# Kernel optimization log

Measured on AMD Instinct MI355X. Metric: run time of the kernel, lower is better.

The kernel has to match this reference:

```python
"""Hybrid autoregressive decoder layer with parallel head groups (Hymba-style).

One pre-norm layer. The token-mixing width D_MIX = D_MODEL is split into two head
groups that read the same RMS-normalised input through ONE combined input
projection: a chunked gated linear attention (GLA) group with a low-rank
data-dependent decay, and a MoBA block-sparse softmax attention group with
partial rotary positions. Their per-group outputs are concatenated and mixed by ONE
output projection. Then a pre-norm cross-attention into 256 memory tokens, a
pre-norm squared-ReLU MLP, and one final RMSNorm.

Inputs:  x (BATCH, SEQ, D_MODEL), mem (BATCH, N_MEM, D_MODEL), per-layer weights
         stacked on a leading DEPTH axis, final norm gain (D_MODEL,).
Output:  (BATCH, SEQ, D_MODEL)
"""
import jax
import jax.numpy as jnp
from jax import lax
import numpy as np

D_MODEL = 4096
BATCH = 4
SEQ = 4096
DEPTH = 1

EPS = 1e-6
N_MEM = 256
D_MIX = D_MODEL
GLA_HEADS = 8
GLA_DV = D_MIX // 2
GLA_DK = GLA_DV // 2
GLA_HEAD_V = GLA_DV // GLA_HEADS
GLA_GATE_RANK = 16
GLA_GATE_NORM = 16.0
GLA_CHUNK = 64
MOBA_WIDTH = D_MIX - GLA_DV
MOBA_HEAD_DIM = 128
MOBA_HEADS = MOBA_WIDTH // MOBA_HEAD_DIM
MOBA_BLOCK = 256
MOBA_TOPK = 3
MOBA_QCHUNK = 16
ROPE_THETA = 500000.0
ROPE_DIM = MOBA_HEAD_DIM // 4
CROSS_HEADS = 4
CROSS_HEAD_DIM = D_MODEL // CROSS_HEADS
D_FF = 4 * D_MODEL
IN_SIZES = (GLA_DK, GLA_DK, GLA_DV, GLA_GATE_RANK, GLA_DV, MOBA_WIDTH, MOBA_WIDTH, MOBA_WIDTH)
IN_WIDTH = 2 * GLA_DK + 2 * GLA_DV + GLA_GATE_RANK + 3 * MOBA_WIDTH


def rms_norm(x, g):
    xf = x.astype(jnp.float32)
    y = xf * lax.rsqrt(jnp.mean(xf * xf, axis=-1, keepdims=True) + EPS)
    return (y * g.astype(jnp.float32)).astype(x.dtype)


def partial_rotary(x, pos):
    half = ROPE_DIM // 2
    inv_freq = ROPE_THETA ** (-jnp.arange(0, ROPE_DIM, 2, dtype=jnp.float32) / ROPE_DIM)
    ang = pos.astype(jnp.float32)[:, None] * inv_freq[None, :]
    cos, sin = jnp.cos(ang), jnp.sin(ang)
    x1, x2, xp = x[..., :half], x[..., half:ROPE_DIM], x[..., ROPE_DIM:]
    rot = jnp.concatenate([x1 * cos - x2 * sin, x1 * sin + x2 * cos], axis=-1)
    return jnp.concatenate([rot.astype(x.dtype), xp], axis=-1)


def gla_chunked(q, k, v, g):
    B, H, S, dk = q.shape
    dv = v.shape[-1]
    C = GLA_CHUNK
    N = S // C
    f32 = jnp.float32
    out_dtype = v.dtype
    q = q.astype(f32) * (dk ** -0.5)
    k, v, g = k.astype(f32), v.astype(f32), g.astype(f32)
    q, k, g = (t.reshape(B, H, N, C, dk) for t in (q, k, g))
    v = v.reshape(B, H, N, C, dv)
    b = jnp.cumsum(g, axis=3)
    b_last = b[:, :, :, -1:, :]
    q_dec = q * jnp.exp(b)
    k_inv = k * jnp.exp(-b)
    k_end = k * jnp.exp(b_last - b)
    causal = jnp.tril(jnp.ones((C, C), dtype=bool))
    A = jnp.where(causal, jnp.einsum('bhnck,bhnsk->bhncs', q_dec, k_inv), 0.0)
    o_intra = jnp.einsum('bhncs,bhnsv->bhncv', A, v)
    dS = jnp.einsum('bhnsk,bhnsv->bhnkv', k_end, v)
    decay = jnp.exp(b_last[:, :, :, 0, :])

    def step(state, inp):
        d, ds = inp
        return state * d[..., None] + ds, state

    s0 = jnp.zeros((B, H, dk, dv), f32)
    _, s_before = lax.scan(step, s0, (jnp.moveaxis(decay, 2, 0), jnp.moveaxis(dS, 2, 0)))
    s_before = jnp.moveaxis(s_before, 0, 2)
    o_inter = jnp.einsum('bhnck,bhnkv->bhncv', q_dec, s_before)
    return (o_intra + o_inter).reshape(B, H, S, dv).astype(out_dtype)


def moba_attention(q, k, v):
    B, H, S, dh = q.shape
    L = MOBA_BLOCK
    NB = -(-S // L)
    pad = NB * L - S
    f32 = jnp.float32
    kp = jnp.pad(k, ((0, 0), (0, 0), (0, pad), (0, 0)))
    vp = jnp.pad(v, ((0, 0), (0, 0), (0, pad), (0, 0)))
    kb = kp.reshape(B, H, NB, L, dh)
    vb = vp.reshape(B, H, NB, L, dh)
    k_mean = jnp.mean(kb.astype(f32), axis=3)
    pos = jnp.arange(S)
    q_blk = pos // L
    gate = jnp.einsum('bhsd,bhnd->bhsn', q.astype(f32), k_mean)
    past = jnp.arange(NB)[None, :] < q_blk[:, None]
    gate = jnp.where(past, gate, -jnp.inf)
    topk = min(MOBA_TOPK, NB)
    _, sel = lax.top_k(gate, topk)
    sel_valid = sel < q_blk[:, None]

    QC = MOBA_QCHUNK
    NQ = S // QC
    qc = jnp.moveaxis(q.reshape(B, H, NQ, QC, dh), 2, 0)
    selc = jnp.moveaxis(sel.reshape(B, H, NQ, QC, topk), 2, 0)
    validc = jnp.moveaxis(sel_valid.reshape(B, H, NQ, QC, topk), 2, 0)
    starts = jnp.arange(NQ) * QC
    b_ix = jnp.arange(B)[:, None, None, None]
    h_ix = jnp.arange(H)[None, :, None, None]
    scale = dh ** -0.5

    def one_chunk(args):
        qq, ss, vv, start = args
        blk = start // L
        k_own = lax.dynamic_index_in_dim(kb, blk, axis=2, keepdims=False)
        v_own = lax.dynamic_index_in_dim(vb, blk, axis=2, keepdims=False)
        q_pos = start + jnp.arange(QC)
        k_pos = blk * L + jnp.arange(L)
        s_own = jnp.einsum('bhqd,bhkd->bhqk', qq, k_own).astype(f32) * scale
        s_own = jnp.where(k_pos[None, :] <= q_pos[:, None], s_own, -jnp.inf)
        k_sel = kb[b_ix, h_ix, ss]
        v_sel = vb[b_ix, h_ix, ss]
        s_sel = jnp.einsum('bhqd,bhqjkd->bhqjk', qq, k_sel).astype(f32) * scale
        s_sel = jnp.where(vv[..., None], s_sel, -jnp.inf).reshape(B, H, QC, topk * L)
        p = jax.nn.softmax(jnp.concatenate([s_own, s_sel], axis=-1), axis=-1)
        p_own = p[..., :L].astype(v.dtype)
        p_sel = p[..., L:].reshape(B, H, QC, topk, L).astype(v.dtype)
        return (jnp.einsum('bhqk,bhkd->bhqd', p_own, v_own)
                + jnp.einsum('bhqjk,bhqjkd->bhqd', p_sel, v_sel))

    o = lax.map(one_chunk, (qc, selc, validc, starts))
    return jnp.moveaxis(o, 0, 2).reshape(B, H, S, dh)


def hybrid_mixer(xn, w_in, w_gate_up, b_gate, gla_norm_g, w_out):
    B, S, _ = xn.shape
    proj = xn @ w_in
    gq, gk, gv, g_low, g_out, mq, mk, mv = jnp.split(
        proj, np.cumsum(IN_SIZES)[:-1].tolist(), axis=-1)

    def heads(t, n):
        return t.reshape(B, S, n, -1).transpose(0, 2, 1, 3)

    g_log = jax.nn.log_sigmoid((g_low @ w_gate_up + b_gate).astype(jnp.float32)) / GLA_GATE_NORM
    o_gla = gla_chunked(heads(gq, GLA_HEADS), heads(gk, GLA_HEADS),
                        heads(gv, GLA_HEADS), heads(g_log, GLA_HEADS))
    o_gla = rms_norm(o_gla.transpose(0, 2, 1, 3), gla_norm_g)
    o_gla = (o_gla * jax.nn.silu(g_out.reshape(B, S, GLA_HEADS, GLA_HEAD_V))).reshape(B, S, GLA_DV)

    pos = jnp.arange(S)
    q = partial_rotary(heads(mq, MOBA_HEADS), pos)
    k = partial_rotary(heads(mk, MOBA_HEADS), pos)
    o_moba = moba_attention(q, k, heads(mv, MOBA_HEADS))
    o_moba = o_moba.transpose(0, 2, 1, 3).reshape(B, S, MOBA_WIDTH)

    return jnp.concatenate([o_gla, o_moba], axis=-1) @ w_out


def cross_attention(hn, mem_n, w_cq, w_ck, w_cv, w_co):
    B, S, D = hn.shape
    M = mem_n.shape[1]
    q = (hn @ w_cq).reshape(B, S, CROSS_HEADS, CROSS_HEAD_DIM)
    k = (mem_n @ w_ck).reshape(B, M, CROSS_HEADS, CROSS_HEAD_DIM)
    v = (mem_n @ w_cv).reshape(B, M, CROSS_HEADS, CROSS_HEAD_DIM)
    s = jnp.einsum('bshd,bmhd->bhsm', q, k).astype(jnp.float32) * (CROSS_HEAD_DIM ** -0.5)
    p = jax.nn.softmax(s, axis=-1).astype(v.dtype)
    o = jnp.einsum('bhsm,bmhd->bshd', p, v).reshape(B, S, D)
    return o @ w_co


def squared_relu_mlp(hn, w_up, w_down):
    return jnp.square(jax.nn.relu(hn @ w_up)) @ w_down


def setup_inputs(seed: int = 0) -> dict:
    key = jax.random.key(seed)
    ks = jax.random.split(key, 20)
    f32 = jnp.float32

    def w(k, shape, fan_in):
        return jax.random.normal(k, shape, f32) * (fan_in ** -0.5)

    def gain(k, shape):
        return 1.0 + 0.02 * jax.random.normal(k, shape, f32)

    L = DEPTH
    return {
        'x': jax.random.normal(ks[0], (BATCH, SEQ, D_MODEL), f32),
        'mem': jax.random.normal(ks[1], (BATCH, N_MEM, D_MODEL), f32),
        'norm_mix_g': gain(ks[2], (L, D_MODEL)),
        'w_in': w(ks[3], (L, D_MODEL, IN_WIDTH), D_MODEL),
        'w_gate_up': w(ks[4], (L, GLA_GATE_RANK, GLA_DK), GLA_GATE_RANK),
        'b_gate': 0.1 * jax.random.normal(ks[5], (L, GLA_DK), f32),
        'gla_norm_g': gain(ks[6], (L, GLA_HEAD_V)),
        'w_out': w(ks[7], (L, D_MIX, D_MODEL), D_MIX),
        'norm_cross_g': gain(ks[8], (L, D_MODEL)),
        'norm_mem_g': gain(ks[9], (L, D_MODEL)),
        'w_cq': w(ks[10], (L, D_MODEL, D_MODEL), D_MODEL),
        'w_ck': w(ks[11], (L, D_MODEL, D_MODEL), D_MODEL),
        'w_cv': w(ks[12], (L, D_MODEL, D_MODEL), D_MODEL),
        'w_co': w(ks[13], (L, D_MODEL, D_MODEL), D_MODEL),
        'norm_mlp_g': gain(ks[14], (L, D_MODEL)),
        'w_up': w(ks[15], (L, D_MODEL, D_FF), D_MODEL),
        'w_down': w(ks[16], (L, D_FF, D_MODEL), D_FF),
        'norm_final_g': gain(ks[17], (D_MODEL,)),
    }


def reference(x, mem, norm_mix_g, w_in, w_gate_up, b_gate, gla_norm_g, w_out,
              norm_cross_g, norm_mem_g, w_cq, w_ck, w_cv, w_co,
              norm_mlp_g, w_up, w_down, norm_final_g):
    h = x
    for l in range(DEPTH):
        h = h + hybrid_mixer(rms_norm(h, norm_mix_g[l]), w_in[l], w_gate_up[l],
                             b_gate[l], gla_norm_g[l], w_out[l])
        h = h + cross_attention(rms_norm(h, norm_cross_g[l]), rms_norm(mem, norm_mem_g[l]),
                                w_cq[l], w_ck[l], w_cv[l], w_co[l])
        h = h + squared_relu_mlp(rms_norm(h, norm_mlp_g[l]), w_up[l], w_down[l])
    return rms_norm(h, norm_final_g)
```

## Files before the change

### kernel.hip

```cpp
#include <hip/hip_runtime.h>
#include <cstdio>
#include <cstdint>

#ifndef PROBE_DUP
#define PROBE_DUP 0
#define PROBE_DUP_N 1
#endif
#ifndef MK_ONE_LAUNCH
#define MK_ONE_LAUNCH 1
#endif

constexpr int BATCH = 4, SEQ = 4096, DM = 4096, T = BATCH * SEQ;
constexpr int NMEM = 256, TM = BATCH * NMEM;
constexpr int INW = 12304, IN_N = 12288, PROJ_LD = 6144;
constexpr int C_GQ = 0, C_GK = 1024, C_GV = 2048, C_GOUT = 4096;
constexpr size_t QKVH_T = (size_t)BATCH * 16 * SEQ * 128;
constexpr int DFF = 16384, U_LD = DFF + 64;
constexpr float EPS = 1e-6f;
constexpr int RQ_LD = DFF + 128;
constexpr int IN_Q0 = 6144;

constexpr size_t MiB = 1u << 20;
constexpr size_t WS_CTL = 0, CTL_ZERO_BYTES = 32768;
constexpr size_t WS_RSTDX = 1 * MiB, WS_RSTD1 = WS_RSTDX + 65536, WS_RSTD2 = WS_RSTD1 + 65536;
constexpr size_t WS_ROPEC = 1 * MiB + 262144, WS_ROPES = WS_ROPEC + 262144, WS_KMEAN = WS_ROPES + 262144;
constexpr size_t WS_GLOW = 3 * MiB, WS_PART = 4 * MiB;
constexpr size_t WS_WIN = 8 * MiB, WS_WOUT = 104 * MiB, WS_WCKV = 136 * MiB, WS_WCQ = 200 * MiB, WS_WCO = 232 * MiB, WS_WUP = 264 * MiB, WS_WDN = 392 * MiB;
constexpr size_t WS_WQK = 520 * MiB, WS_WVO = 552 * MiB, WS_KCVC = 584 * MiB, WS_MEMN = 600 * MiB, WS_HB = 608 * MiB, WS_BIG = 736 * MiB, WS_DECAY = 1252 * MiB, WS_WGLOW = 1253 * MiB, WS_END = 1254 * MiB;
constexpr size_t WS_UQ = 8 * MiB, WS_WDQ = 268 * MiB;
constexpr size_t WS_PROJ = WS_BIG, WS_QKVH = WS_BIG + 192 * MiB, WS_OMIX = WS_BIG + 384 * MiB, WS_P = WS_BIG, WS_U = WS_BIG;

#define GAS __attribute__((address_space(1)))
#define LAS __attribute__((address_space(3)))
typedef unsigned short bf16_t;
typedef short bf16x8 __attribute__((ext_vector_type(8)));
typedef short s16x4 __attribute__((ext_vector_type(4)));
typedef float f32x2 __attribute__((ext_vector_type(2)));
typedef float f32x4 __attribute__((ext_vector_type(4)));
typedef float f32x16 __attribute__((ext_vector_type(16)));
typedef unsigned u32x2 __attribute__((ext_vector_type(2)));
typedef unsigned u32x4 __attribute__((ext_vector_type(4)));
typedef int i32x4 __attribute__((ext_vector_type(4)));

__device__ __forceinline__ unsigned cvt_pk_bf16(float lo, float hi) { unsigned r; asm volatile("v_cvt_pk_bf16_f32 %0, %1, %2" : "=v"(r) : "v"(lo), "v"(hi)); return r; }
__device__ __forceinline__ float bf2f(unsigned short b) { return __uint_as_float(((unsigned)b) << 16); }
__device__ __forceinline__ float bflo(unsigned w) { return __uint_as_float(w << 16); }
__device__ __forceinline__ float bfhi(unsigned w) { return __uint_as_float(w & 0xffff0000u); }

namespace pg8 {
constexpr int BM = 256, BK = 64, HALF = 128, HTB = HALF * BK * 2, STAGE_BYTES = 8 * HTB, NXCD = 8, WGM = 8;
__host__ __device__ __forceinline__ int lds_byte(int r, int c) { const int st = (r >> 4) * 2 + (c >> 5), rr = r & 15, cc = c & 31, ob = rr * 64 + cc * 2; return st * 1024 + (ob ^ (((ob >> 9) & 1) << 5)); }
// ... 120 lines not shown
    __device__ __forceinline__ void operator()(const f32x4 (&acc)[2][2][4][2], const Unit& u, int wr, int wc, int fr, int fq) const {
        const int row0 = u.pm * BM + wr * 64 + fr, col0 = u.pn * BM + wc * 32 + 8 * fq;
        float rsv[2][4];
#pragma unroll
        for (int ai = 0; ai < 2; ++ai)
#pragma unroll
            for (int m = 0; m < 4; ++m) rsv[ai][m] = RS_LDS ? ((const LAS float*)131072)[wr * 64 + fr + ai * HALF + m * 16] : (rstd ? rstd[row0 + ai * HALF + m * 16] : 1.f);
#pragma unroll
        for (int ai = 0; ai < 2; ++ai)
#pragma unroll
            for (int m = 0; m < 4; ++m) { const int row = row0 + ai * HALF + m * 16; const float rs = rsv[ai][m]; bf16_t* rowp = O + (size_t)row * ldc + col0;
#pragma unroll
                for (int bj = 0; bj < 2; ++bj) { f32x4 v0 = acc[ai][bj][m][0] * rs, v1 = acc[ai][bj][m][1] * rs;
                    if (ACT == 1) {
#pragma unroll
                        for (int j = 0; j < 4; ++j) { const float a = fmaxf(v0[j], 0.f), b = fmaxf(v1[j], 0.f); v0[j] = a * a; v1[j] = b * b; } }
                    u32x4 w; w.x = cvt_pk_bf16(v0[0], v0[1]); w.y = cvt_pk_bf16(v0[2], v0[3]); w.z = cvt_pk_bf16(v1[0], v1[1]); w.w = cvt_pk_bf16(v1[2], v1[3]);
                    *(u32x4*)(rowp + bj * HALF) = w; } }
    }
};
struct EpiProjMoba {
    static constexpr bool PERM = true, AFTER_DRAIN = false;
    bf16_t* O; bf16_t* QH; const float* rowq; const float* cscale; const float* ropec; const float* ropes; int pn0;
    __host__ __device__ static int qk_pos(int d) {
        if (d < 32) { const int nn = d >> 4, t = d & 15; return 32 * (t >> 2) + 4 * nn + (t & 3); }
        const int e = d - 32, wc = e / 24, r = e - 24 * wc; return 32 * wc + 8 * (1 + (r >> 3)) + (r & 7); }
    __device__ __forceinline__ void operator()(const i32x4 (&acc)[2][2][4][2], const Unit& u, int wr, int wc, int fr, int fq) const {
        const int row0 = u.pm * BM + wr * 64 + fr, col0 = u.pn * BM + wc * 32 + 8 * fq, pa = u.pn + pn0;
        f32x4 cs[2][2];
#pragma unroll
        for (int bj = 0; bj < 2; ++bj) { cs[bj][0] = *(const f32x4*)(cscale + col0 + bj * HALF); cs[bj][1] = *(const f32x4*)(cscale + col0 + bj * HALF + 4); }
        const bool hm = pa >= 24, rope = hm && (pa < 40), rl = rope && (fq == 0);
        const int t3 = (pa - 24) >> 3, hp = (pa - 24) & 7;
        float rsv[2][4]; f32x4 rcb[2], rsb[2], cd = {1.f, 1.f, 1.f, 1.f}, sd = {0.f, 0.f, 0.f, 0.f};
#pragma unroll
        for (int ai = 0; ai < 2; ++ai) { rcb[ai] = cd; rsb[ai] = sd;
#pragma unroll
            for (int m = 0; m < 4; ++m) rsv[ai][m] = rowq[row0 + ai * HALF + m * 16]; }
        if (rope) { cd = *(const f32x4*)(ropec + 16 * 16 + 4 * wc); sd = *(const f32x4*)(ropes + 16 * 16 + 4 * wc);
#pragma unroll
            for (int ai = 0; ai < 2; ++ai) { const int pos = (row0 + ai * HALF) & (SEQ - 1); rcb[ai] = *(const f32x4*)(ropec + pos * 16 + 4 * wc); rsb[ai] = *(const f32x4*)(ropes + pos * 16 + 4 * wc); } }
#pragma unroll
        for (int ai = 0; ai < 2; ++ai) { f32x4 c = rcb[ai], sn = rsb[ai];
#pragma unroll
            for (int m = 0; m < 4; ++m) { const int row = row0 + ai * HALF + m * 16; const float rs = rsv[ai][m];
                bf16_t* rowp = hm ? QH + (size_t)t3 * QKVH_T + ((size_t)((row >> 12) * 16 + 2 * hp) * SEQ + (row & (SEQ - 1))) * 128 + wc * 32 + 8 * fq : O + (size_t)row * PROJ_LD + pa * BM + wc * 32 + 8 * fq;
                const size_t bjstep = hm ? (size_t)SEQ * 128 : (size_t)HALF;
#pragma unroll
                for (int bj = 0; bj < 2; ++bj) { const i32x4 a0 = acc[ai][bj][m][0], a1 = acc[ai][bj][m][1];
                    f32x4 v0 = (f32x4){(float)a0[0], (float)a0[1], (float)a0[2], (float)a0[3]} * cs[bj][0] * rs, v1 = (f32x4){(float)a1[0], (float)a1[1], (float)a1[2], (float)a1[3]} * cs[bj][1] * rs;
                    if (rope) { const f32x4 r0 = v0 * c - v1 * sn, r1 = v0 * sn + v1 * c;
#pragma unroll
                        for (int jj = 0; jj < 4; ++jj) { v0[jj] = rl ? r0[jj] : v0[jj]; v1[jj] = rl ? r1[jj] : v1[jj]; } }
                    u32x4 w; w.x = cvt_pk_bf16(v0[0], v0[1]); w.y = cvt_pk_bf16(v0[2], v0[3]); w.z = cvt_pk_bf16(v1[0], v1[1]); w.w = cvt_pk_bf16(v1[2], v1[3]);
                    *(u32x4*)(rowp + bj * bjstep) = w; }
                if (rope) { const f32x4 c2 = c * cd - sn * sd, s2 = sn * cd + c * sd; c = c2; sn = s2; } } }
    }
};
struct EpiUpI8 {
    static constexpr bool PERM = true, AFTER_DRAIN = false;
    bf16_t* O; int ldc; const float* rowq; const float* cscale;
    __device__ __forceinline__ void operator()(const i32x4 (&acc)[2][2][4][2], const Unit& u, int wr, int wc, int fr, int fq) const {
        const int row0 = u.pm * BM + wr * 64 + fr, col0 = u.pn * BM + wc * 32 + 8 * fq;
        f32x4 cs[2][2];
#pragma unroll
        for (int bj = 0; bj < 2; ++bj) { cs[bj][0] = *(const f32x4*)(cscale + col0 + bj * HALF); cs[bj][1] = *(const f32x4*)(cscale + col0 + bj * HALF + 4); }
        float rsv[2][4];
#pragma unroll
        for (int ai = 0; ai < 2; ++ai)
#pragma unroll
            for (int m = 0; m < 4; ++m) rsv[ai][m] = rowq[row0 + ai * HALF + m * 16];
#pragma unroll
        for (int ai = 0; ai < 2; ++ai)
#pragma unroll
            for (int m = 0; m < 4; ++m) { const int row = row0 + ai * HALF + m * 16; const float rs = rsv[ai][m]; bf16_t* rowp = O + (size_t)row * ldc + col0;
#pragma unroll
                for (int bj = 0; bj < 2; ++bj) { const i32x4 a0 = acc[ai][bj][m][0], a1 = acc[ai][bj][m][1];
                    f32x4 v0 = (f32x4){(float)a0[0], (float)a0[1], (float)a0[2], (float)a0[3]} * cs[bj][0] * rs, v1 = (f32x4){(float)a1[0], (float)a1[1], (float)a1[2], (float)a1[3]} * cs[bj][1] * rs;
#pragma unroll
                    for (int j = 0; j < 4; ++j) { const float a = fmaxf(v0[j], 0.f), b = fmaxf(v1[j], 0.f); v0[j] = a * a; v1[j] = b * b; }
                    u32x4 w; w.x = cvt_pk_bf16(v0[0], v0[1]); w.y = cvt_pk_bf16(v0[2], v0[3]); w.z = cvt_pk_bf16(v1[0], v1[1]); w.w = cvt_pk_bf16(v1[2], v1[3]);
                    *(u32x4*)(rowp + bj * HALF) = w; } }
    }
};
template <bool BASE_F32> struct EpiResid {
    static constexpr bool PERM = true, AFTER_DRAIN = false;
    static_assert(!BASE_F32, "the residual base is bf16 in every phase of this kernel");
    const void* base; bf16_t* hout; float* part;
    __device__ __forceinline__ void operator()(const f32x4 (&acc)[2][2][4][2], const Unit& u, int wr, int wc, int fr, int fq) const {
        const int row0 = u.pm * BM + wr * 64 + fr, col0 = u.pn * BM + wc * 32 + 8 * fq;
#pragma unroll
        for (int ai = 0; ai < 2; ++ai) {
            u32x4 bw[4][2];
#pragma unroll
            for (int m = 0; m < 4; ++m)
#pragma unroll
                for (int bj = 0; bj < 2; ++bj) bw[m][bj] = *(const u32x4*)((const bf16_t*)base + (size_t)(row0 + ai * HALF + m * 16) * DM + col0 + bj * HALF);
#pragma unroll
            for (int m = 0; m < 4; ++m) { const int row = row0 + ai * HALF + m * 16; const size_t off = (size_t)row * DM + col0; float ss = 0.f;
#pragma unroll
                for (int bj = 0; bj < 2; ++bj) { const u32x4 w = bw[m][bj];
                    const f32x4 b0 = {bflo(w.x), bfhi(w.x), bflo(w.y), bfhi(w.y)}, b1 = {bflo(w.z), bfhi(w.z), bflo(w.w), bfhi(w.w)};
                    const f32x4 o0 = b0 + acc[ai][bj][m][0], o1 = b1 + acc[ai][bj][m][1];
                    ss += ((o0[0] * o0[0] + o0[1] * o0[1]) + (o0[2] * o0[2] + o0[3] * o0[3])) + ((o1[0] * o1[0] + o1[1] * o1[1]) + (o1[2] * o1[2] + o1[3] * o1[3]));
                    u32x4 w2; w2.x = cvt_pk_bf16(o0[0], o0[1]); w2.y = cvt_pk_bf16(o0[2], o0[3]); w2.z = cvt_pk_bf16(o1[0], o1[1]); w2.w = cvt_pk_bf16(o1[2], o1[3]);
// ... 640 lines not shown
        p0_finish(b, w1, scr, lane);
    }
}
__device__ __forceinline__ float absmax8(const u32x4 (&w)[8]) { float mx = 0.f;
#pragma unroll
    for (int j = 0; j < 8; ++j) mx = fmaxf(mx, fmaxf(fmaxf(fmaxf(fabsf(bflo(w[j].x)), fabsf(bfhi(w[j].x))), fmaxf(fabsf(bflo(w[j].y)), fabsf(bfhi(w[j].y)))), fmaxf(fmaxf(fabsf(bflo(w[j].z)), fabsf(bfhi(w[j].z))), fmaxf(fabsf(bflo(w[j].w)), fabsf(bfhi(w[j].w))))));
#pragma unroll
    for (int o = 1; o < 64; o <<= 1) mx = fmaxf(mx, __shfl_xor(mx, o));
    return mx; }
__device__ __forceinline__ void quant_store8(const u32x4 (&w)[8], float inv, signed char* dst, int lane) { u32x2* qp = (u32x2*)dst + lane;
#pragma unroll
    for (int j = 0; j < 8; ++j) { const unsigned ww[4] = {w[j].x, w[j].y, w[j].z, w[j].w}; unsigned o2[2];
#pragma unroll
        for (int h2 = 0; h2 < 2; ++h2) { const int q0 = (int)rintf(bflo(ww[2 * h2]) * inv), q1 = (int)rintf(bfhi(ww[2 * h2]) * inv), q2 = (int)rintf(bflo(ww[2 * h2 + 1]) * inv), q3 = (int)rintf(bfhi(ww[2 * h2 + 1]) * inv);
            o2[h2] = (unsigned)(q0 & 255) | ((unsigned)(q1 & 255) << 8) | ((unsigned)(q2 & 255) << 16) | ((unsigned)(q3 & 255) << 24); }
        u32x2 o; o.x = o2[0]; o.y = o2[1]; qp[64 * j] = o; } }
__device__ __forceinline__ void quant_rows2(const bf16_t* s0, const bf16_t* s1, signed char* d0, signed char* d1, int lane, float& step0, float& step1) {
    const u32x4* p0 = (const u32x4*)s0 + lane; const u32x4* p1 = (const u32x4*)s1 + lane; u32x4 w0[8], w1[8];
#pragma unroll
    for (int j = 0; j < 8; ++j) { w0[j] = p0[64 * j]; w1[j] = p1[64 * j]; }
    step0 = fmaxf(absmax8(w0), 1e-30f) * (1.0f / 127.0f); step1 = fmaxf(absmax8(w1), 1e-30f) * (1.0f / 127.0f);
    quant_store8(w0, 1.0f / step0, d0, lane); quant_store8(w1, 1.0f / step1, d1, lane);
}
__device__ __forceinline__ void rot_load(u32x4 (&w)[8], const bf16_t* src, int tl) {
#pragma unroll
    for (int j = 0; j < 8; ++j) w[j] = __builtin_nontemporal_load((const u32x4*)src + j * 256 + tl);
}
template <bool CENTER>
__device__ __forceinline__ void rot_finish(const u32x4 (&w)[8], signed char* dst, LAS float* red, int tl, int half, int wv4, int lane, float& step_out, float& sum_out) {
    f32x2 pr[32];
#pragma unroll
    for (int j = 0; j < 8; ++j) { pr[4 * j] = (f32x2){bflo(w[j].x), bfhi(w[j].x)}; pr[4 * j + 1] = (f32x2){bflo(w[j].y), bfhi(w[j].y)}; pr[4 * j + 2] = (f32x2){bflo(w[j].z), bfhi(w[j].z)}; pr[4 * j + 3] = (f32x2){bflo(w[j].w), bfhi(w[j].w)}; }
#pragma unroll
    for (int i = 0; i < 32; ++i) { const float a = pr[i][0], b = pr[i][1]; pr[i] = (f32x2){a + b, a - b}; }
#pragma unroll
    for (int h = 1; h < 32; h <<= 1)
#pragma unroll
        for (int i = 0; i < 32; ++i) if (!(i & h)) { const f32x2 a = pr[i], b = pr[i + h]; pr[i] = a + b; pr[i + h] = a - b; }
    float sm = pr[0][0];
#pragma unroll
    for (int o = 1; o < 64; o <<= 1) sm += __shfl_xor(sm, o);
    float mx = 0.f;
    if (CENTER) {
        if (lane == 0) red[half * 4 + wv4] = sm;
        __syncthreads();
        sm = (red[half * 4] + red[half * 4 + 1]) + (red[half * 4 + 2] + red[half * 4 + 3]);
        pr[0][0] -= sm * (64.0f / DFF);
    }
#pragma unroll
    for (int i = 0; i < 32; ++i) mx = fmaxf(mx, fmaxf(fabsf(pr[i][0]), fabsf(pr[i][1])));
#pragma unroll
    for (int o = 1; o < 64; o <<= 1) mx = fmaxf(mx, __shfl_xor(mx, o));
    if (lane == 0) { red[16 + half * 4 + wv4] = mx; if (!CENTER) red[half * 4 + wv4] = sm; }
    __syncthreads();
    mx = fmaxf(fmaxf(red[16 + half * 4], red[16 + half * 4 + 1]), fmaxf(red[16 + half * 4 + 2], red[16 + half * 4 + 3]));
    if (!CENTER) sm = (red[half * 4] + red[half * 4 + 1]) + (red[half * 4 + 2] + red[half * 4 + 3]);
    const float step = fmaxf(mx, 1e-30f) * (1.0f / 127.0f), inv = 1.0f / step;
#pragma unroll
    for (int jj = 0; jj < 4; ++jj) { unsigned o4[4];
#pragma unroll
        for (int d = 0; d < 4; ++d) { const f32x2 a = pr[8 * jj + 2 * d] * inv, b = pr[8 * jj + 2 * d + 1] * inv;
            const int q0 = (int)rintf(a[0]), q1 = (int)rintf(a[1]), q2 = (int)rintf(b[0]), q3 = (int)rintf(b[1]);
            o4[d] = (unsigned)(q0 & 255) | ((unsigned)(q1 & 255) << 8) | ((unsigned)(q2 & 255) << 16) | ((unsigned)(q3 & 255) << 24); }
        u32x4 o; o.x = o4[0]; o.y = o4[1]; o.z = o4[2]; o.w = o4[3]; *((u32x4*)dst + jj * 256 + tl) = o; }
    step_out = step; sum_out = sm;
    __syncthreads();
}
template <bool CENTER, class Fin>
__device__ __forceinline__ void rot_rows(const bf16_t* src, size_t src_ld, signed char* dst, int row0, int n, LAS float* red, int tl, int half, int wv4, int lane, Fin fin) {
    u32x4 wa[8], wb[8]; float st, sm;
    rot_load(wa, src + (size_t)(row0 + half) * src_ld, tl);
    for (int it = 0; it < n; it += 2) {
        const int ra = row0 + 2 * it + half, rb = ra + 2;
        rot_load(wb, src + (size_t)rb * src_ld, tl);
        rot_finish<CENTER>(wa, dst + (size_t)ra * RQ_LD, red, tl, half, wv4, lane, st, sm); if (tl == 0) fin(ra, st, sm);
        if (it + 2 < n) rot_load(wa, src + (size_t)(rb + 2) * src_ld, tl);
        rot_finish<CENTER>(wb, dst + (size_t)rb * RQ_LD, red, tl, half, wv4, lane, st, sm); if (tl == 0) fin(rb, st, sm);
    }
}
struct Args { const float* in[18]; float* out; unsigned char* ws; int ph_lo, ph_hi; };
__global__ void __launch_bounds__(NWAVES * 64, 2) fwd(Args args) {
    extern __shared__ __attribute__((aligned(16))) unsigned char lds[];
    Frame F;
    F.lds = (LAS unsigned char*)lds; F.ldsg = (char*)lds;
    F.tid = threadIdx.x; F.lane = F.tid & 63; F.wave = __builtin_amdgcn_readfirstlane(F.tid >> 6);
    F.G = gridDim.x; { const int bx = blockIdx.x; F.vcu = (F.G % 8 == 0) ? (bx % 8) * (F.G / 8) + bx / 8 : bx; }
    F.ws = args.ws; F.out = args.out;
    unsigned char* ws = args.ws;
    volatile LAS unsigned* MISC = (volatile LAS unsigned*)(F.lds + MISC_OFF);
    for (int u = F.tid; u < (LDS_BYTES - LDSCTL_OFF) / 4; u += NWAVES * 64) ((LAS unsigned*)(F.lds + LDSCTL_OFF))[u] = 0u;
    __syncthreads();
    XcdBarrier bar; bar.bar = (unsigned*)(ws + WS_CTL) + CW_BAR; bar.x = 0; bar.st = nullptr;
    if (MK_ONE_LAUNCH) bar = xcd_barrier_post((unsigned*)(ws + WS_CTL) + CW_BAR, MISC + 8);
    const int lo = args.ph_lo, hi = args.ph_hi;
#ifndef PH_MASK
#define PH_MASK 0xFFFF
#endif
#define IN(k) (((PH_MASK >> (k)) & 1) && lo <= (k) && (k) < hi)
#define SEAM(k) do { if (IN(k) && IN((k) + 1)) xcd_barrier(bar); } while (0)

#define ARGP(k) (((const float* const volatile*)((const Args*)__builtin_amdgcn_kernarg_segment_ptr())->in)[k])
#define in_x ARGP(0)
#define in_mem ARGP(1)
#define g_mix ARGP(2)
#define w_in ARGP(3)
#define w_gate_up ARGP(4)
#define b_gate ARGP(5)
#define gla_norm_g ARGP(6)
#define w_out ARGP(7)
#define g_cross ARGP(8)
#define g_mem ARGP(9)
#define w_cq ARGP(10)
#define w_ck ARGP(11)
#define w_cv ARGP(12)
#define w_co ARGP(13)
#define g_mlp ARGP(14)
#define w_up ARGP(15)
#define w_down ARGP(16)
#define g_final ARGP(17)
    float* rstd_x = (float*)(ws + WS_RSTDX); float* colq = (float*)(ws + WS_RSTD1); float* rowq = (float*)(ws + WS_RSTD2);
    signed char* W_upq = (signed char*)F.out + 128 * MiB; signed char* hq = (signed char*)F.out + 192 * MiB;
    float* colq_up = (float*)(ws + WS_WGLOW + 262144); float* rowq2 = (float*)(ws + WS_WGLOW + 393216);
    signed char* uq = (signed char*)(ws + WS_UQ); signed char* Wdq = (signed char*)(ws + WS_WDQ);
    float* sw_dn = (float*)(ws + WS_WGLOW + 524288); float* cw_dn = sw_dn + 4096; float* sa_u = cw_dn + 4096; float* m_u = sa_u + T;
    signed char* xq = (signed char*)(ws + WS_OMIX); signed char* W_inq = (signed char*)(ws + WS_OMIX + 64 * MiB);
    float* ropec = (float*)(ws + WS_ROPEC); float* ropes = (float*)(ws + WS_ROPES); float* kmean = (float*)(ws + WS_KMEAN);
    float* glow = (float*)(ws + WS_GLOW); float* part = (float*)(ws + WS_PART);
    bf16_t* W_inT = (bf16_t*)(ws + WS_WIN); bf16_t* W_outT = (bf16_t*)(ws + WS_WOUT); bf16_t* W_ckvT = (bf16_t*)(ws + WS_WCKV); bf16_t* W_cqb = (bf16_t*)(ws + WS_WCQ);
    bf16_t* W_coT = (bf16_t*)(ws + WS_WCO); bf16_t* W_upT = (bf16_t*)(ws + WS_WUP); bf16_t* W_dnT = (bf16_t*)(ws + WS_WDN);
    bf16_t* WqkT = (bf16_t*)(ws + WS_WQK); bf16_t* WvoT = (bf16_t*)(ws + WS_WVO); bf16_t* kcvc = (bf16_t*)(ws + WS_KCVC); bf16_t* memn = (bf16_t*)(ws + WS_MEMN);
    bf16_t* hb = (bf16_t*)(ws + WS_HB); bf16_t* proj = (bf16_t*)(ws + WS_PROJ); bf16_t* qkvh = (bf16_t*)(ws + WS_QKVH); bf16_t* omix = (bf16_t*)(ws + WS_OMIX); bf16_t* Pm = (bf16_t*)(ws + WS_P); bf16_t* Ub = (bf16_t*)(ws + WS_U);
    bf16_t* dSt = (bf16_t*)F.out;
    float* decay = (float*)(ws + WS_DECAY); bf16_t* W_glowT = (bf16_t*)(ws + WS_WGLOW);
    const int gw = F.vcu * NWAVES + F.wave, NGW = F.G * NWAVES;

    constexpr int NQB = (IN_N - IN_Q0) / 64;
    static_assert(NQB <= 200, "P0 needs some workgroups without an int8 in-projection block");
    if (IN(0)) {
        LAS float* scr = (LAS float*)(F.lds + F.wave * 17408);
        const int bx = (int)blockIdx.x;
        if (bx < NQB) {
            const int nb = IN_Q0 / 64 + bx, src0 = (nb * 64 >= 4096) ? 16 : 0;
            { const float* wsrc = w_in; const float* gsrc = g_mix; const int wv = F.wave;
              p0_pipe(8, [&](int i) { return p0_item(wsrc, INW, DM, gsrc, W_inT, IN_N / 64, src0, 0, (wv + 8 * i) * (IN_N / 64) + nb); }, scr, F.lane); }
            VM_WAIT(); __syncthreads();
            for (int p = 0; p < 4; ++p) { const int n = 64 * bx + 8 * F.wave + 2 * p; float s0, s1;
                const int na = n < 4096 ? (n & ~127) + pg8::EpiProjMoba::qk_pos(n & 127) : n, nb = n < 4096 ? (n & ~127) + pg8::EpiProjMoba::qk_pos((n + 1) & 127) : n + 1;
                quant_rows2(W_inT + (size_t)(IN_Q0 + n) * DM, W_inT + (size_t)(IN_Q0 + n + 1) * DM, W_inq + (size_t)na * DM, W_inq + (size_t)nb * DM, F.lane, s0, s1);
                if (F.lane == 0) { colq[na] = s0; colq[nb] = s1; } }
        } else {
            constexpr int I_INL = (DM / 64) * (IN_Q0 / 64);
            for (int it = (bx - NQB) * NWAVES + F.wave; it < I_INL; it += (256 - NQB) * NWAVES) { const int kb = it / (IN_Q0 / 64), nb = it % (IN_Q0 / 64);
                p0_transpose64(w_in, INW, DM, g_mix, W_inT, IN_N / 64, (nb * 64 >= 4096) ? 16 : 0, 0, scr, kb * (IN_N / 64) + nb, F.lane); }
        }
        { int m, mstep, mcnt;
          if (bx < NQB) { m = bx * 48 + F.wave * 6; mstep = 1; mcnt = 6; } else { m = NQB * 48 + (bx - NQB) * NWAVES + F.wave; mstep = (256 - NQB) * NWAVES; mcnt = T; }
          for (int j = 0; j < mcnt && m < T; ++j, m += mstep) {
            const f32x4* xr = (const f32x4*)(in_x + (size_t)m * DM) + F.lane; f32x4 v[16]; float s2 = 0.f;
#pragma unroll
            for (int j2 = 0; j2 < 16; ++j2) { v[j2] = __builtin_nontemporal_load(xr + 64 * j2); s2 += (v[j2][0] * v[j2][0] + v[j2][1] * v[j2][1]) + (v[j2][2] * v[j2][2] + v[j2][3] * v[j2][3]); }
            const float rs = 1.0f / sqrtf(wave_sum(s2) * (1.0f / DM) + EPS);
            float mx = 0.f;
#pragma unroll
            for (int j2 = 0; j2 < 16; ++j2) mx = fmaxf(fmaxf(mx, fmaxf(fabsf(v[j2][0]), fabsf(v[j2][1]))), fmaxf(fabsf(v[j2][2]), fabsf(v[j2][3])));
#pragma unroll
            for (int o = 1; o < 64; o <<= 1) mx = fmaxf(mx, __shfl_xor(mx, o));
            const float step = fmaxf(mx, 1e-30f) * (1.0f / 127.0f), inv = 1.0f / step;
            if (F.lane == 0) { rstd_x[m] = rs; rowq[m] = rs * step; }
            u32x2* o8 = (u32x2*)(hb + (size_t)m * DM) + F.lane; unsigned* q4 = (unsigned*)(xq + (size_t)m * DM) + F.lane;
#pragma unroll
            for (int j2 = 0; j2 < 16; ++j2) { u32x2 w; w.x = cvt_pk_bf16(v[j2][0], v[j2][1]); w.y = cvt_pk_bf16(v[j2][2], v[j2][3]); o8[64 * j2] = w;
                const int q0 = (int)rintf(v[j2][0] * inv), q1 = (int)rintf(v[j2][1] * inv), q2 = (int)rintf(v[j2][2] * inv), q3 = (int)rintf(v[j2][3] * inv);
// ... 141 lines not shown
        pg8::gemm_phase<pg8::EpiResid<false>, pg8::StaticOrder, pg8::StdPtrs, true>(F.lds, P, S, E);
    }
    SEAM(6);
    if (IN(7)) {
        pg8::StdPtrs P{(const char*)hb, (const char*)WqkT, DM, DM, DM, 16, (size_t)1024 * DM * 2}; pg8::StaticOrder S; S.init(T, 1024, F.G, (int)blockIdx.x);
        pg8::EpiSoftmax E{Pm, part};
        pg8::gemm_phase<pg8::EpiSoftmax, pg8::StaticOrder, pg8::StdPtrs, false>(F.lds, P, S, E);
    }
    SEAM(7);
    if (IN(8)) {
        pg8::StdPtrs P{(const char*)Pm, (const char*)WvoT, 1024, 1024, 1024, 16, (size_t)DM * 1024 * 2}; pg8::StaticOrder S; S.init(T, DM, F.G, (int)blockIdx.x);
        pg8::EpiResid<false> E{(const void*)hb, hb, part};
        pg8::gemm_phase<pg8::EpiResid<false>, pg8::StaticOrder, pg8::StdPtrs, true>(F.lds, P, S, E);
    }
    SEAM(8);
    if (IN(9)) {
        for (int row = gw; row < T; row += 2 * NGW) { const int row2 = row + NGW;
            const float pa = part[(size_t)row * 64 + F.lane], pb = part[(size_t)row2 * 64 + F.lane];
            float st0, st1; quant_rows2(hb + (size_t)row * DM, hb + (size_t)row2 * DM, hq + (size_t)row * DM, hq + (size_t)row2 * DM, F.lane, st0, st1);
            const float rsa = 1.0f / sqrtf(wave_sum(pa) * (1.0f / DM) + EPS), rsb = 1.0f / sqrtf(wave_sum(pb) * (1.0f / DM) + EPS);
            if (F.lane == 0) { rowq2[row] = rsa * st0; rowq2[row2] = rsb * st1; }
        }
        { LAS float* red = (LAS float*)F.lds; const int half = F.wave >> 2, wv4 = F.wave & 3, tl = F.tid & 255;
          rot_rows<false>(W_dnT, (size_t)DFF, Wdq, (int)blockIdx.x * 16, 8, red, tl, half, wv4, F.lane, [&](int n, float st, float sm) { sw_dn[n] = st * (1.0f / 64.0f); cw_dn[n] = sm; }); }
    }
    SEAM(9);
    if (IN(10)) {
        pg8::StdPtrs P{(const char*)hq, (const char*)W_upq, DM / 2, DM / 2, DM / 2, 0, 0}; pg8::StaticOrder S; S.init(T, DFF, F.G, (int)blockIdx.x);
        pg8::EpiUpI8 E{Ub, U_LD, rowq2, colq_up};
        pg8::gemm_phase<pg8::EpiUpI8, pg8::StaticOrder, pg8::StdPtrs, true, true>(F.lds, P, S, E);
    }
    SEAM(10);
    if (IN(11)) {
        LAS float* red = (LAS float*)F.lds; const int half = F.wave >> 2, wv4 = F.wave & 3, tl = F.tid & 255;
        rot_rows<true>(Ub, (size_t)U_LD, uq, (int)blockIdx.x * 64, 32, red, tl, half, wv4, F.lane, [&](int row, float st, float sm) { sa_u[row] = st; m_u[row] = sm * (1.0f / DFF); });
    }
    SEAM(11);
    if (IN(12)) {
        pg8::StdPtrs P{(const char*)uq, (const char*)Wdq, DFF / 2, RQ_LD / 2, RQ_LD / 2, 0, 0}; pg8::StaticOrder S; S.init(T, DM, F.G, (int)blockIdx.x);
        pg8::EpiResidI8 E{hb, hb, part, sa_u, m_u, sw_dn, cw_dn};
        pg8::gemm_phase<pg8::EpiResidI8, pg8::StaticOrder, pg8::StdPtrs, true, true>(F.lds, P, S, E);
    }
    SEAM(12);
    if (IN(13)) {
        const f32x4* gfp = (const f32x4*)g_final + 2 * F.lane;
        for (int row = gw; row < T; row += 2 * NGW) {
            const int row2 = row + NGW;
            const float pa = part[(size_t)row * 64 + F.lane], pb = part[(size_t)row2 * 64 + F.lane];
            const u32x4* hp = (const u32x4*)(hb + (size_t)row * DM) + F.lane; const u32x4* hq = (const u32x4*)(hb + (size_t)row2 * DM) + F.lane; u32x4 wa[8], wb[8];
#pragma unroll
            for (int j = 0; j < 8; ++j) { wa[j] = hp[64 * j]; wb[j] = hq[64 * j]; }
            const float rsa = 1.0f / sqrtf(wave_sum(pa) * (1.0f / DM) + EPS), rsb = 1.0f / sqrtf(wave_sum(pb) * (1.0f / DM) + EPS);
            f32x4* oa = (f32x4*)(F.out + (size_t)row * DM) + 2 * F.lane; f32x4* ob = (f32x4*)(F.out + (size_t)row2 * DM) + 2 * F.lane;
#pragma unroll
            for (int j = 0; j < 8; ++j) { const f32x4 g0 = gfp[128 * j], g1 = gfp[128 * j + 1]; const u32x4 w = wa[j], w2 = wb[j];
                const f32x4 v0 = {bflo(w.x) * g0[0] * rsa, bfhi(w.x) * g0[1] * rsa, bflo(w.y) * g0[2] * rsa, bfhi(w.y) * g0[3] * rsa}, v1 = {bflo(w.z) * g1[0] * rsa, bfhi(w.z) * g1[1] * rsa, bflo(w.w) * g1[2] * rsa, bfhi(w.w) * g1[3] * rsa};
                const f32x4 u0 = {bflo(w2.x) * g0[0] * rsb, bfhi(w2.x) * g0[1] * rsb, bflo(w2.y) * g0[2] * rsb, bfhi(w2.y) * g0[3] * rsb}, u1 = {bflo(w2.z) * g1[0] * rsb, bfhi(w2.z) * g1[1] * rsb, bflo(w2.w) * g1[2] * rsb, bfhi(w2.w) * g1[3] * rsb};
                __builtin_nontemporal_store(v0, oa + 128 * j); __builtin_nontemporal_store(v1, oa + 128 * j + 1); __builtin_nontemporal_store(u0, ob + 128 * j); __builtin_nontemporal_store(u1, ob + 128 * j + 1); } }
// ... 31 lines not shown
```

Baseline: 5.153 ms.

## Store MLP up-projection as per-block u8 with scales and apply squaring on reload

The up-projection epilogue now writes the ReLU'd activations as unsigned 8-bit values with one fp32 scale per 32-column block, instead of bf16 values already squared. The rotation/requantisation phase reads these u8 values and scales, squares them, and then does the Hadamard-style rotation, so the large intermediate U tensor moves about half the bytes. The MoBA rope epilogue is also rewritten to use a cross-lane shuffle with per-row cos/sin loads, replacing the recurrent angle update and the permuted column layout. Quantising before squaring adds precision error to the MLP activations.

```diff
diff --git a/kernel.hip b/kernel.hip
--- a/kernel.hip
+++ b/kernel.hip
@@ -17,6 +17,7 @@
 constexpr size_t QKVH_T = (size_t)BATCH * 16 * SEQ * 128;
 constexpr int DFF = 16384, U_LD = DFF + 64;
 constexpr float EPS = 1e-6f;
+constexpr int R8_LD = DFF + 128;
 constexpr int RQ_LD = DFF + 128;
 constexpr int IN_Q0 = 6144;
 
@@ -27,6 +28,7 @@
 constexpr size_t WS_GLOW = 3 * MiB, WS_PART = 4 * MiB;
 constexpr size_t WS_WIN = 8 * MiB, WS_WOUT = 104 * MiB, WS_WCKV = 136 * MiB, WS_WCQ = 200 * MiB, WS_WCO = 232 * MiB, WS_WUP = 264 * MiB, WS_WDN = 392 * MiB;
 constexpr size_t WS_WQK = 520 * MiB, WS_WVO = 552 * MiB, WS_KCVC = 584 * MiB, WS_MEMN = 600 * MiB, WS_HB = 608 * MiB, WS_BIG = 736 * MiB, WS_DECAY = 1252 * MiB, WS_WGLOW = 1253 * MiB, WS_END = 1254 * MiB;
+constexpr size_t WS_R8S = 336 * MiB;
 constexpr size_t WS_UQ = 8 * MiB, WS_WDQ = 268 * MiB;
 constexpr size_t WS_PROJ = WS_BIG, WS_QKVH = WS_BIG + 192 * MiB, WS_OMIX = WS_BIG + 384 * MiB, WS_P = WS_BIG, WS_U = WS_BIG;
 
@@ -193,44 +195,46 @@
 struct EpiProjMoba {
     static constexpr bool PERM = true, AFTER_DRAIN = false;
     bf16_t* O; bf16_t* QH; const float* rowq; const float* cscale; const float* ropec; const float* ropes; int pn0;
-    __host__ __device__ static int qk_pos(int d) {
-        if (d < 32) { const int nn = d >> 4, t = d & 15; return 32 * (t >> 2) + 4 * nn + (t & 3); }
-        const int e = d - 32, wc = e / 24, r = e - 24 * wc; return 32 * wc + 8 * (1 + (r >> 3)) + (r & 7); }
     __device__ __forceinline__ void operator()(const i32x4 (&acc)[2][2][4][2], const Unit& u, int wr, int wc, int fr, int fq) const {
         const int row0 = u.pm * BM + wr * 64 + fr, col0 = u.pn * BM + wc * 32 + 8 * fq, pa = u.pn + pn0;
         f32x4 cs[2][2];
 #pragma unroll
         for (int bj = 0; bj < 2; ++bj) { cs[bj][0] = *(const f32x4*)(cscale + col0 + bj * HALF); cs[bj][1] = *(const f32x4*)(cscale + col0 + bj * HALF + 4); }
-        const bool hm = pa >= 24, rope = hm && (pa < 40), rl = rope && (fq == 0);
+        const bool hm = pa >= 24, rope = hm && (pa < 40) && (wc == 0);
         const int t3 = (pa - 24) >> 3, hp = (pa - 24) & 7;
-        float rsv[2][4]; f32x4 rcb[2], rsb[2], cd = {1.f, 1.f, 1.f, 1.f}, sd = {0.f, 0.f, 0.f, 0.f};
-#pragma unroll
-        for (int ai = 0; ai < 2; ++ai) { rcb[ai] = cd; rsb[ai] = sd;
-#pragma unroll
-            for (int m = 0; m < 4; ++m) rsv[ai][m] = rowq[row0 + ai * HALF + m * 16]; }
-        if (rope) { cd = *(const f32x4*)(ropec + 16 * 16 + 4 * wc); sd = *(const f32x4*)(ropes + 16 * 16 + 4 * wc);
-#pragma unroll
-            for (int ai = 0; ai < 2; ++ai) { const int pos = (row0 + ai * HALF) & (SEQ - 1); rcb[ai] = *(const f32x4*)(ropec + pos * 16 + 4 * wc); rsb[ai] = *(const f32x4*)(ropes + pos * 16 + 4 * wc); } }
-#pragma unroll
-        for (int ai = 0; ai < 2; ++ai) { f32x4 c = rcb[ai], sn = rsb[ai];
+        float rsv[2][4];
+#pragma unroll
+        for (int ai = 0; ai < 2; ++ai)
+#pragma unroll
+            for (int m = 0; m < 4; ++m) rsv[ai][m] = rowq[row0 + ai * HALF + m * 16];
+        f32x4 nc0 = {1.f, 1.f, 1.f, 1.f}, nc1 = nc0, ns0 = {0.f, 0.f, 0.f, 0.f}, ns1 = ns0;
+        if (rope) { const int pos = row0 & (SEQ - 1); const float* cp = ropec + pos * 16 + 8 * (fq & 1); const float* sp = ropes + pos * 16 + 8 * (fq & 1);
+            nc0 = *(const f32x4*)cp; nc1 = *(const f32x4*)(cp + 4); ns0 = *(const f32x4*)sp; ns1 = *(const f32x4*)(sp + 4); }
+#pragma unroll
+        for (int ai = 0; ai < 2; ++ai)
 #pragma unroll
             for (int m = 0; m < 4; ++m) { const int row = row0 + ai * HALF + m * 16; const float rs = rsv[ai][m];
                 bf16_t* rowp = hm ? QH + (size_t)t3 * QKVH_T + ((size_t)((row >> 12) * 16 + 2 * hp) * SEQ + (row & (SEQ - 1))) * 128 + wc * 32 + 8 * fq : O + (size_t)row * PROJ_LD + pa * BM + wc * 32 + 8 * fq;
                 const size_t bjstep = hm ? (size_t)SEQ * 128 : (size_t)HALF;
+                f32x4 c0 = nc0, c1 = nc1, s0 = ns0, s1 = ns1;
+                if (rope) {
+                    if (ai * 4 + m < 7) { const int g1 = ai * 4 + m + 1, pos = (row0 + (g1 >> 2) * HALF + (g1 & 3) * 16) & (SEQ - 1); const float* cp = ropec + pos * 16 + 8 * (fq & 1); const float* sp = ropes + pos * 16 + 8 * (fq & 1);
+                        nc0 = *(const f32x4*)cp; nc1 = *(const f32x4*)(cp + 4); ns0 = *(const f32x4*)sp; ns1 = *(const f32x4*)(sp + 4); }
+                    if (fq < 2) { s0 = -s0; s1 = -s1; } }
 #pragma unroll
                 for (int bj = 0; bj < 2; ++bj) { const i32x4 a0 = acc[ai][bj][m][0], a1 = acc[ai][bj][m][1];
                     f32x4 v0 = (f32x4){(float)a0[0], (float)a0[1], (float)a0[2], (float)a0[3]} * cs[bj][0] * rs, v1 = (f32x4){(float)a1[0], (float)a1[1], (float)a1[2], (float)a1[3]} * cs[bj][1] * rs;
-                    if (rope) { const f32x4 r0 = v0 * c - v1 * sn, r1 = v0 * sn + v1 * c;
-#pragma unroll
-                        for (int jj = 0; jj < 4; ++jj) { v0[jj] = rl ? r0[jj] : v0[jj]; v1[jj] = rl ? r1[jj] : v1[jj]; } }
+                    if (rope) { f32x4 p0, p1;
+#pragma unroll
+                        for (int j = 0; j < 4; ++j) { p0[j] = __shfl_xor(v0[j], 32); p1[j] = __shfl_xor(v1[j], 32); }
+                        v0 = v0 * c0 + p0 * s0; v1 = v1 * c1 + p1 * s1; }
                     u32x4 w; w.x = cvt_pk_bf16(v0[0], v0[1]); w.y = cvt_pk_bf16(v0[2], v0[3]); w.z = cvt_pk_bf16(v1[0], v1[1]); w.w = cvt_pk_bf16(v1[2], v1[3]);
-                    *(u32x4*)(rowp + bj * bjstep) = w; }
-                if (rope) { const f32x4 c2 = c * cd - sn * sd, s2 = sn * cd + c * sd; c = c2; sn = s2; } } }
+                    *(u32x4*)(rowp + bj * bjstep) = w; } }
     }
 };
 struct EpiUpI8 {
     static constexpr bool PERM = true, AFTER_DRAIN = false;
-    bf16_t* O; int ldc; const float* rowq; const float* cscale;
+    unsigned char* O; float* S8; const float* rowq; const float* cscale;
     __device__ __forceinline__ void operator()(const i32x4 (&acc)[2][2][4][2], const Unit& u, int wr, int wc, int fr, int fq) const {
         const int row0 = u.pm * BM + wr * 64 + fr, col0 = u.pn * BM + wc * 32 + 8 * fq;
         f32x4 cs[2][2];
@@ -244,14 +248,24 @@
 #pragma unroll
         for (int ai = 0; ai < 2; ++ai)
 #pragma unroll
-            for (int m = 0; m < 4; ++m) { const int row = row0 + ai * HALF + m * 16; const float rs = rsv[ai][m]; bf16_t* rowp = O + (size_t)row * ldc + col0;
+            for (int m = 0; m < 4; ++m) { const int row = row0 + ai * HALF + m * 16; const float rs = rsv[ai][m]; unsigned char* rowp = O + (size_t)row * R8_LD + col0;
+                f32x4 v[2][2]; float mx = 0.f;
 #pragma unroll
                 for (int bj = 0; bj < 2; ++bj) { const i32x4 a0 = acc[ai][bj][m][0], a1 = acc[ai][bj][m][1];
-                    f32x4 v0 = (f32x4){(float)a0[0], (float)a0[1], (float)a0[2], (float)a0[3]} * cs[bj][0] * rs, v1 = (f32x4){(float)a1[0], (float)a1[1], (float)a1[2], (float)a1[3]} * cs[bj][1] * rs;
-#pragma unroll
-                    for (int j = 0; j < 4; ++j) { const float a = fmaxf(v0[j], 0.f), b = fmaxf(v1[j], 0.f); v0[j] = a * a; v1[j] = b * b; }
-                    u32x4 w; w.x = cvt_pk_bf16(v0[0], v0[1]); w.y = cvt_pk_bf16(v0[2], v0[3]); w.z = cvt_pk_bf16(v1[0], v1[1]); w.w = cvt_pk_bf16(v1[2], v1[3]);
-                    *(u32x4*)(rowp + bj * HALF) = w; } }
+                    v[bj][0] = (f32x4){(float)a0[0], (float)a0[1], (float)a0[2], (float)a0[3]} * cs[bj][0] * rs; v[bj][1] = (f32x4){(float)a1[0], (float)a1[1], (float)a1[2], (float)a1[3]} * cs[bj][1] * rs;
+#pragma unroll
+                    for (int jj = 0; jj < 4; ++jj) { v[bj][0][jj] = fmaxf(v[bj][0][jj], 0.f); v[bj][1][jj] = fmaxf(v[bj][1][jj], 0.f); mx = fmaxf(mx, fmaxf(v[bj][0][jj], v[bj][1][jj])); } }
+                mx = fmaxf(mx, __shfl_xor(mx, 16)); mx = fmaxf(mx, __shfl_xor(mx, 32));
+                const float inv = mx > 0.f ? 255.0f / mx : 0.f;
+                if (fq == 0) S8[(size_t)row * 256 + u.pn * 4 + wc] = mx * (1.0f / 255.0f);
+#pragma unroll
+                for (int bj = 0; bj < 2; ++bj) { u32x2 w; unsigned q = 0u;
+#pragma unroll
+                    for (int jj = 0; jj < 4; ++jj) q = __builtin_amdgcn_cvt_pk_u8_f32(rintf(v[bj][0][jj] * inv), jj, q);
+                    w.x = q; q = 0u;
+#pragma unroll
+                    for (int jj = 0; jj < 4; ++jj) q = __builtin_amdgcn_cvt_pk_u8_f32(rintf(v[bj][1][jj] * inv), jj, q);
+                    w.y = q; *(u32x2*)(rowp + bj * HALF) = w; } }
     }
 };
 template <bool BASE_F32> struct EpiResid {
@@ -938,15 +952,28 @@
     step0 = fmaxf(absmax8(w0), 1e-30f) * (1.0f / 127.0f); step1 = fmaxf(absmax8(w1), 1e-30f) * (1.0f / 127.0f);
     quant_store8(w0, 1.0f / step0, d0, lane); quant_store8(w1, 1.0f / step1, d1, lane);
 }
-__device__ __forceinline__ void rot_load(u32x4 (&w)[8], const bf16_t* src, int tl) {
-#pragma unroll
-    for (int j = 0; j < 8; ++j) w[j] = __builtin_nontemporal_load((const u32x4*)src + j * 256 + tl);
-}
-template <bool CENTER>
-__device__ __forceinline__ void rot_finish(const u32x4 (&w)[8], signed char* dst, LAS float* red, int tl, int half, int wv4, int lane, float& step_out, float& sum_out) {
+template <bool U8> __device__ __forceinline__ void rot_load(u32x4 (&w)[8], float (&st)[4], const void* src, const float* steps, int tl) {
+    if (U8) {
+#pragma unroll
+        for (int j = 0; j < 4; ++j) { const int p = j * 256 + tl; w[j] = __builtin_nontemporal_load((const u32x4*)src + p); st[j] = steps[(p >> 4) * 4 + ((p & 7) >> 1)]; }
+    } else {
+#pragma unroll
+        for (int j = 0; j < 4; ++j) { const int p = j * 256 + tl; w[2 * j] = __builtin_nontemporal_load((const u32x4*)src + 2 * p); w[2 * j + 1] = __builtin_nontemporal_load((const u32x4*)src + 2 * p + 1); }
+    }
+}
+template <bool CENTER, bool U8>
+__device__ __forceinline__ void rot_finish(const u32x4 (&w)[8], const float (&st)[4], signed char* dst, LAS float* red, int tl, int half, int wv4, int lane, float& step_out, float& sum_out) {
     f32x2 pr[32];
-#pragma unroll
-    for (int j = 0; j < 8; ++j) { pr[4 * j] = (f32x2){bflo(w[j].x), bfhi(w[j].x)}; pr[4 * j + 1] = (f32x2){bflo(w[j].y), bfhi(w[j].y)}; pr[4 * j + 2] = (f32x2){bflo(w[j].z), bfhi(w[j].z)}; pr[4 * j + 3] = (f32x2){bflo(w[j].w), bfhi(w[j].w)}; }
+    if (U8) {
+#pragma unroll
+        for (int j = 0; j < 4; ++j) { const unsigned ww[4] = {w[j].x, w[j].y, w[j].z, w[j].w};
+#pragma unroll
+            for (int d = 0; d < 4; ++d) { f32x2 ra = {(float)(ww[d] & 255u), (float)((ww[d] >> 8) & 255u)}, rb = {(float)((ww[d] >> 16) & 255u), (float)(ww[d] >> 24)};
+                ra = ra * st[j]; rb = rb * st[j]; pr[8 * j + 2 * d] = ra * ra; pr[8 * j + 2 * d + 1] = rb * rb; } }
+    } else {
+#pragma unroll
+        for (int j = 0; j < 8; ++j) { pr[4 * j] = (f32x2){bflo(w[j].x), bfhi(w[j].x)}; pr[4 * j + 1] = (f32x2){bflo(w[j].y), bfhi(w[j].y)}; pr[4 * j + 2] = (f32x2){bflo(w[j].z), bfhi(w[j].z)}; pr[4 * j + 3] = (f32x2){bflo(w[j].w), bfhi(w[j].w)}; }
+    }
 #pragma unroll
     for (int i = 0; i < 32; ++i) { const float a = pr[i][0], b = pr[i][1]; pr[i] = (f32x2){a + b, a - b}; }
 #pragma unroll
@@ -975,23 +1002,23 @@
 #pragma unroll
     for (int jj = 0; jj < 4; ++jj) { unsigned o4[4];
 #pragma unroll
-        for (int d = 0; d < 4; ++d) { const f32x2 a = pr[8 * jj + 2 * d] * inv, b = pr[8 * jj + 2 * d + 1] * inv;
-            const int q0 = (int)rintf(a[0]), q1 = (int)rintf(a[1]), q2 = (int)rintf(b[0]), q3 = (int)rintf(b[1]);
-            o4[d] = (unsigned)(q0 & 255) | ((unsigned)(q1 & 255) << 8) | ((unsigned)(q2 & 255) << 16) | ((unsigned)(q3 & 255) << 24); }
+        for (int d = 0; d < 4; ++d) { const f32x2 a = pr[8 * jj + 2 * d] * inv + 128.0f, b = pr[8 * jj + 2 * d + 1] * inv + 128.0f;
+            unsigned q = __builtin_amdgcn_cvt_pk_u8_f32(rintf(a[0]), 0, 0u); q = __builtin_amdgcn_cvt_pk_u8_f32(rintf(a[1]), 1, q); q = __builtin_amdgcn_cvt_pk_u8_f32(rintf(b[0]), 2, q); q = __builtin_amdgcn_cvt_pk_u8_f32(rintf(b[1]), 3, q);
+            o4[d] = q ^ 0x80808080u; }
         u32x4 o; o.x = o4[0]; o.y = o4[1]; o.z = o4[2]; o.w = o4[3]; *((u32x4*)dst + jj * 256 + tl) = o; }
     step_out = step; sum_out = sm;
     __syncthreads();
 }
-template <bool CENTER, class Fin>
-__device__ __forceinline__ void rot_rows(const bf16_t* src, size_t src_ld, signed char* dst, int row0, int n, LAS float* red, int tl, int half, int wv4, int lane, Fin fin) {
-    u32x4 wa[8], wb[8]; float st, sm;
-    rot_load(wa, src + (size_t)(row0 + half) * src_ld, tl);
+template <bool CENTER, bool U8, class Fin>
+__device__ __forceinline__ void rot_rows(const unsigned char* src, size_t src_ld_bytes, const float* steps, signed char* dst, int row0, int n, LAS float* red, int tl, int half, int wv4, int lane, Fin fin) {
+    u32x4 wa[8], wb[8]; float sa[4] = {0.f, 0.f, 0.f, 0.f}, sb[4] = {0.f, 0.f, 0.f, 0.f}; float st, sm;
+    rot_load<U8>(wa, sa, src + (size_t)(row0 + half) * src_ld_bytes, steps + (size_t)(row0 + half) * 256, tl);
     for (int it = 0; it < n; it += 2) {
         const int ra = row0 + 2 * it + half, rb = ra + 2;
-        rot_load(wb, src + (size_t)rb * src_ld, tl);
-        rot_finish<CENTER>(wa, dst + (size_t)ra * RQ_LD, red, tl, half, wv4, lane, st, sm); if (tl == 0) fin(ra, st, sm);
-        if (it + 2 < n) rot_load(wa, src + (size_t)(rb + 2) * src_ld, tl);
-        rot_finish<CENTER>(wb, dst + (size_t)rb * RQ_LD, red, tl, half, wv4, lane, st, sm); if (tl == 0) fin(rb, st, sm);
+        rot_load<U8>(wb, sb, src + (size_t)rb * src_ld_bytes, steps + (size_t)rb * 256, tl);
+        rot_finish<CENTER, U8>(wa, sa, dst + (size_t)ra * RQ_LD, red, tl, half, wv4, lane, st, sm); if (tl == 0) fin(ra, st, sm);
+        if (it + 2 < n) rot_load<U8>(wa, sa, src + (size_t)(rb + 2) * src_ld_bytes, steps + (size_t)(rb + 2) * 256, tl);
+        rot_finish<CENTER, U8>(wb, sb, dst + (size_t)rb * RQ_LD, red, tl, half, wv4, lane, st, sm); if (tl == 0) fin(rb, st, sm);
     }
 }
 struct Args { const float* in[18]; float* out; unsigned char* ws; int ph_lo, ph_hi; };
@@ -1037,7 +1064,7 @@
     float* rstd_x = (float*)(ws + WS_RSTDX); float* colq = (float*)(ws + WS_RSTD1); float* rowq = (float*)(ws + WS_RSTD2);
     signed char* W_upq = (signed char*)F.out + 128 * MiB; signed char* hq = (signed char*)F.out + 192 * MiB;
     float* colq_up = (float*)(ws + WS_WGLOW + 262144); float* rowq2 = (float*)(ws + WS_WGLOW + 393216);
-    signed char* uq = (signed char*)(ws + WS_UQ); signed char* Wdq = (signed char*)(ws + WS_WDQ);
+    float* r8s = (float*)(ws + WS_R8S); signed char* uq = (signed char*)(ws + WS_UQ); signed char* Wdq = (signed char*)(ws + WS_WDQ);
     float* sw_dn = (float*)(ws + WS_WGLOW + 524288); float* cw_dn = sw_dn + 4096; float* sa_u = cw_dn + 4096; float* m_u = sa_u + T;
     signed char* xq = (signed char*)(ws + WS_OMIX); signed char* W_inq = (signed char*)(ws + WS_OMIX + 64 * MiB);
     float* ropec = (float*)(ws + WS_ROPEC); float* ropes = (float*)(ws + WS_ROPES); float* kmean = (float*)(ws + WS_KMEAN);
@@ -1061,9 +1088,8 @@
               p0_pipe(8, [&](int i) { return p0_item(wsrc, INW, DM, gsrc, W_inT, IN_N / 64, src0, 0, (wv + 8 * i) * (IN_N / 64) + nb); }, scr, F.lane); }
             VM_WAIT(); __syncthreads();
             for (int p = 0; p < 4; ++p) { const int n = 64 * bx + 8 * F.wave + 2 * p; float s0, s1;
-                const int na = n < 4096 ? (n & ~127) + pg8::EpiProjMoba::qk_pos(n & 127) : n, nb = n < 4096 ? (n & ~127) + pg8::EpiProjMoba::qk_pos((n + 1) & 127) : n + 1;
-                quant_rows2(W_inT + (size_t)(IN_Q0 + n) * DM, W_inT + (size_t)(IN_Q0 + n + 1) * DM, W_inq + (size_t)na * DM, W_inq + (size_t)nb * DM, F.lane, s0, s1);
-                if (F.lane == 0) { colq[na] = s0; colq[nb] = s1; } }
+                quant_rows2(W_inT + (size_t)(IN_Q0 + n) * DM, W_inT + (size_t)(IN_Q0 + n + 1) * DM, W_inq + (size_t)n * DM, W_inq + (size_t)(n + 1) * DM, F.lane, s0, s1);
+                if (F.lane == 0) { colq[n] = s0; colq[n + 1] = s1; } }
         } else {
             constexpr int I_INL = (DM / 64) * (IN_Q0 / 64);
             for (int it = (bx - NQB) * NWAVES + F.wave; it < I_INL; it += (256 - NQB) * NWAVES) { const int kb = it / (IN_Q0 / 64), nb = it % (IN_Q0 / 64);
@@ -1251,18 +1277,18 @@
             if (F.lane == 0) { rowq2[row] = rsa * st0; rowq2[row2] = rsb * st1; }
         }
         { LAS float* red = (LAS float*)F.lds; const int half = F.wave >> 2, wv4 = F.wave & 3, tl = F.tid & 255;
-          rot_rows<false>(W_dnT, (size_t)DFF, Wdq, (int)blockIdx.x * 16, 8, red, tl, half, wv4, F.lane, [&](int n, float st, float sm) { sw_dn[n] = st * (1.0f / 64.0f); cw_dn[n] = sm; }); }
+          rot_rows<false, false>((const unsigned char*)W_dnT, (size_t)DFF * 2, r8s  , Wdq, (int)blockIdx.x * 16, 8, red, tl, half, wv4, F.lane, [&](int n, float st, float sm) { sw_dn[n] = st * (1.0f / 64.0f); cw_dn[n] = sm; }); }
     }
     SEAM(9);
     if (IN(10)) {
         pg8::StdPtrs P{(const char*)hq, (const char*)W_upq, DM / 2, DM / 2, DM / 2, 0, 0}; pg8::StaticOrder S; S.init(T, DFF, F.G, (int)blockIdx.x);
-        pg8::EpiUpI8 E{Ub, U_LD, rowq2, colq_up};
+        pg8::EpiUpI8 E{(unsigned char*)Ub, r8s, rowq2, colq_up};
         pg8::gemm_phase<pg8::EpiUpI8, pg8::StaticOrder, pg8::StdPtrs, true, true>(F.lds, P, S, E);
     }
     SEAM(10);
     if (IN(11)) {
         LAS float* red = (LAS float*)F.lds; const int half = F.wave >> 2, wv4 = F.wave & 3, tl = F.tid & 255;
-        rot_rows<true>(Ub, (size_t)U_LD, uq, (int)blockIdx.x * 64, 32, red, tl, half, wv4, F.lane, [&](int row, float st, float sm) { sa_u[row] = st; m_u[row] = sm * (1.0f / DFF); });
+        rot_rows<true, true>((const unsigned char*)Ub, (size_t)R8_LD, r8s, uq, (int)blockIdx.x * 64, 32, red, tl, half, wv4, F.lane, [&](int row, float st, float sm) { sa_u[row] = st; m_u[row] = sm * (1.0f / DFF); });
     }
     SEAM(11);
     if (IN(12)) {
```

Measured after the change: 5.131 ms, median of 2. Within noise of the previous version (-0.4%).
